# Performance work log

Hardware: AMD Instinct MI355X
Metric: run time of the kernel (lower is better)

## Reference

```python
import math
import jax, jax.numpy as jnp
from jax import lax
import numpy as np

D_MODEL = 1024
BATCH = 8
SEQ = 2048
DEPTH = 4
DEC_BATCH = 1
DEC_SEQ = 16384

N_Q_HEADS = 8
N_KV_HEADS = 2
Q_PER_KV = N_Q_HEADS // N_KV_HEADS
HEAD_DIM = D_MODEL // N_Q_HEADS
DIFF_DIM = HEAD_DIM // 2
D_FF = 2816
BLOCK_Q = 128
WINDOW = 128
GRID_W = 64
N_BUCKETS = 32
MAX_DISTANCE = 128
ROPE_THETA = 10000.0
EPS = 1e-6
N_SUBLAYERS = 3
N_BRANCH = 3
N_BIAS_HEADS = 2 * N_Q_HEADS
Q_W = N_Q_HEADS * HEAD_DIM
KV_W = N_KV_HEADS * HEAD_DIM
BRANCH_IN = Q_W + 2 * KV_W
W_IN_COLS = N_BRANCH * BRANCH_IN + N_BRANCH * D_MODEL
NEG = -1e30


F32 = jnp.float32


def rms_norm(x, g):
    x32 = x.astype(F32)
    y = x32 * lax.rsqrt(jnp.mean(x32 * x32, axis=-1, keepdims=True) + EPS)
    return (y * g.astype(F32)).astype(x.dtype)


def t5_bucket(rel):
    half = N_BUCKETS // 2
    max_exact = half // 2
    ret = jnp.where(rel > 0, half, 0)
    n = jnp.abs(rel)
    large = max_exact + (jnp.log(jnp.maximum(n, 1).astype(F32) / max_exact)
                         / math.log(MAX_DISTANCE / max_exact) * (half - max_exact)).astype(jnp.int32)
    large = jnp.minimum(large, half - 1)
    return ret + jnp.where(n < max_exact, n, large)


def axial_rope_tables(seq):
    rows = seq // GRID_W
    row = jnp.repeat(jnp.arange(rows), GRID_W).astype(F32)
    col = jnp.tile(jnp.arange(GRID_W), rows).astype(F32)
    nfreq = HEAD_DIM // 4
    inv = ROPE_THETA ** (-jnp.arange(nfreq, dtype=F32) / nfreq)
    ang_r = row[:, None] * inv
    ang_c = col[:, None] * inv
    ang = jnp.concatenate([ang_r, ang_r, ang_c, ang_c], axis=-1)
    return jnp.cos(ang), jnp.sin(ang)


def rotate_half(u):
    u1, u2 = jnp.split(u, 2, axis=-1)
    return jnp.concatenate([-u2, u1], axis=-1)


def apply_axial_rope(x, cos, sin):
    x32 = x.astype(F32)
    xr, xc = jnp.split(x32, 2, axis=-1)
    rot = jnp.concatenate([rotate_half(xr), rotate_half(xc)], axis=-1)
    return (x32 * cos[None, :, None, :] + rot * sin[None, :, None, :]).astype(x.dtype)


def to_blocks(q):
    b, s = q.shape[:2]
    return q.reshape(b, s // BLOCK_Q, BLOCK_Q, N_KV_HEADS, Q_PER_KV, -1).transpose(1, 0, 2, 3, 4, 5)


def from_blocks(o):
    nb, b = o.shape[:2]
    return o.transpose(1, 0, 2, 3, 4, 5).reshape(b, nb * BLOCK_Q, -1)


def axial_rope_attention(q, k, v, cos, sin):
    q = apply_axial_rope(q, cos, sin)
    k = apply_axial_rope(k, cos, sin)
    scale = HEAD_DIM ** -0.5

    def block(qb):
        sc = jnp.einsum('bqgrd,bkgd->bgrqk', qb, k).astype(F32) * scale
        p = jax.nn.softmax(sc, axis=-1).astype(v.dtype)
        return jnp.einsum('bgrqk,bkgd->bqgrd', p, v)

    return from_blocks(lax.map(block, to_blocks(q)))


def sink_window_attention(q, k, v, sink, bias_table):
    b, s = q.shape[:2]
    nb = s // BLOCK_Q
    pad = ((0, 0), (BLOCK_Q, BLOCK_Q), (0, 0), (0, 0))

    def band(t):
        tp = jnp.pad(t, pad).reshape(b, nb + 2, BLOCK_Q, N_KV_HEADS, HEAD_DIM)
        return jnp.concatenate([tp[:, :-2], tp[:, 1:-1], tp[:, 2:]], axis=2)

    kb, vb = band(k), band(v)
    qb = q.reshape(b, nb, BLOCK_Q, N_KV_HEADS, Q_PER_KV, HEAD_DIM)
    i = jnp.arange(BLOCK_Q)
    j = jnp.arange(3 * BLOCK_Q)
    rel = j[None, :] - BLOCK_Q - i[:, None]
    kpos = jnp.arange(nb)[:, None] * BLOCK_Q - BLOCK_Q + j[None, :]
    allowed = (jnp.abs(rel) <= WINDOW)[None] & ((kpos >= 0) & (kpos < s))[:, None, :]
    bias = bias_table[:, :N_Q_HEADS][t5_bucket(rel)]
    bias = bias.transpose(2, 0, 1).reshape(N_KV_HEADS, Q_PER_KV, BLOCK_Q, 3 * BLOCK_Q).astype(F32)
    scale = HEAD_DIM ** -0.5
    sc = jnp.einsum('bnqgrd,bnkgd->bngrqk', qb, kb).astype(F32) * scale + bias
    sc = jnp.where(allowed[None, :, None, None], sc, NEG)
    sink_col = jnp.broadcast_to(sink.astype(F32).reshape(N_KV_HEADS, Q_PER_KV, 1, 1), sc.shape[:-1] + (1,))
    p = jax.nn.softmax(jnp.concatenate([sc, sink_col], axis=-1), axis=-1)[..., :-1].astype(v.dtype)
    o = jnp.einsum('bngrqk,bnkgd->bnqgrd', p, vb)
    return o.reshape(b, s, -1)


def diff_attention(q, k, v, lam, lam_init, g_subln, bias_table):
    b, s = q.shape[:2]
    nb = s // BLOCK_Q
    q1, q2 = jnp.split(q, 2, axis=-1)
    k1, k2 = jnp.split(k, 2, axis=-1)
    scale = DIFF_DIM ** -0.5
    keypos = jnp.arange(s)
    table_c = bias_table[:, N_Q_HEADS:]

    def block(args):
        idx, q1b, q2b = args
        qpos = idx * BLOCK_Q + jnp.arange(BLOCK_Q)
        rel = keypos[None, :] - qpos[:, None]
        bias = table_c[t5_bucket(rel)]
        bias = bias.transpose(2, 0, 1).reshape(N_KV_HEADS, Q_PER_KV, BLOCK_Q, s).astype(F32)
        p1 = jax.nn.softmax(jnp.einsum('bqgrd,bkgd->bgrqk', q1b, k1).astype(F32) * scale + bias, axis=-1)
        p2 = jax.nn.softmax(jnp.einsum('bqgrd,bkgd->bgrqk', q2b, k2).astype(F32) * scale + bias, axis=-1)
        w = (p1 - lam * p2).astype(v.dtype)
        return jnp.einsum('bgrqk,bkgd->bqgrd', w, v)

    o = from_blocks(lax.map(block, (jnp.arange(nb), to_blocks(q1), to_blocks(q2))))
    o = rms_norm(o.reshape(b, s, N_Q_HEADS, HEAD_DIM), g_subln) * (1.0 - lam_init)
    return o.reshape(b, s, -1)


def swiglu(h, w_in_ff, w_out_ff):
    gate, up = jnp.split(h @ w_in_ff, 2, axis=-1)
    return (jax.nn.silu(gate) * up) @ w_out_ff


def trunk(x, c, p):
    b, s, _ = x.shape
    cos, sin = axial_rope_tables(s)
    split_idx = [int(v) for v in np.cumsum([Q_W, KV_W, KV_W] * N_BRANCH)]
    for l in range(DEPTH):
        mod = (jax.nn.silu(c) @ p['w_ada'][l] + p['b_ada'][l]).reshape(b, 3 * N_SUBLAYERS, 1, D_MODEL)

        def modulate(h, jj):
            return rms_norm(h, p['g_norm'][l, jj]) * (1.0 + mod[:, 3 * jj + 1]) + mod[:, 3 * jj]

        x = x + 0.5 * mod[:, 2] * swiglu(modulate(x, 0), p['w_ff_in'][l, 0], p['w_ff_out'][l, 0])

        n = modulate(x, 1)
        qa, ka, va, qb, kb, vb, qc, kc, vc, gates = jnp.split(n @ p['w_in'][l], split_idx, axis=-1)
        hq = (b, s, N_Q_HEADS, HEAD_DIM)
        hk = (b, s, N_KV_HEADS, HEAD_DIM)
        qa = rms_norm(qa.reshape(hq), p['g_qa'][l])
        ka = rms_norm(ka.reshape(hk), p['g_ka'][l])
        out_a = axial_rope_attention(qa, ka, va.reshape(hk), cos, sin)

        qb = rms_norm(qb.reshape(hq), p['g_qb'][l])
        kb = rms_norm(kb.reshape(hk), p['g_kb'][l])
        out_b = sink_window_attention(qb, kb, vb.reshape(hk), p['sink'][l], p['rel_bias'])

        qc = rms_norm(qc.reshape(b, s, N_Q_HEADS, 2, DIFF_DIM), p['g_qc'][l]).reshape(hq)
        kc = rms_norm(kc.reshape(b, s, N_KV_HEADS, 2, DIFF_DIM), p['g_kc'][l]).reshape(hk)
        lam_init = 0.8 - 0.6 * math.exp(-0.3 * l)
        lam = (jnp.exp(jnp.sum(p['lam_q1'][l].astype(F32) * p['lam_k1'][l].astype(F32)))
               - jnp.exp(jnp.sum(p['lam_q2'][l].astype(F32) * p['lam_k2'][l].astype(F32))) + lam_init)
        out_c = diff_attention(qc, kc, vc.reshape(hk), lam, lam_init, p['g_subln'][l], p['rel_bias'])

        g_a, g_b, g_c = jnp.split(jax.nn.sigmoid(gates), N_BRANCH, axis=-1)
        merged = g_a * out_a + g_b * out_b + g_c * out_c
        x = x + mod[:, 5] * (merged @ p['w_o'][l])

        x = x + 0.5 * mod[:, 8] * swiglu(modulate(x, 2), p['w_ff_in'][l, 1], p['w_ff_out'][l, 1])
    return x


def setup_inputs(seed: int = 0) -> dict:
    key = jax.random.key(seed)
    ks = jax.random.split(key, 24)

    def nrm(k, shape, scale):
        return jax.random.normal(k, shape, F32) * scale

    return {
        'x_prompt': nrm(ks[0], (BATCH, SEQ, D_MODEL), 1.0),
        'x_sample': nrm(ks[1], (DEC_BATCH, DEC_SEQ, D_MODEL), 1.0),
        'c_prompt': nrm(ks[2], (BATCH, D_MODEL), 1.0),
        'c_sample': nrm(ks[3], (DEC_BATCH, D_MODEL), 1.0),
        'w_ada': nrm(ks[4], (DEPTH, D_MODEL, 3 * N_SUBLAYERS * D_MODEL), 0.5 * D_MODEL ** -0.5),
        'b_ada': nrm(ks[5], (DEPTH, 3 * N_SUBLAYERS * D_MODEL), 0.02),
        'g_norm': 1.0 + nrm(ks[6], (DEPTH, N_SUBLAYERS, D_MODEL), 0.02),
        'w_ff_in': nrm(ks[7], (DEPTH, 2, D_MODEL, 2 * D_FF), D_MODEL ** -0.5),
        'w_ff_out': nrm(ks[8], (DEPTH, 2, D_FF, D_MODEL), D_FF ** -0.5),
        'w_in': nrm(ks[9], (DEPTH, D_MODEL, W_IN_COLS), D_MODEL ** -0.5),
        'w_o': nrm(ks[10], (DEPTH, D_MODEL, D_MODEL), D_MODEL ** -0.5),
        'g_qa': 1.0 + nrm(ks[11], (DEPTH, HEAD_DIM), 0.02),
        'g_ka': 1.0 + nrm(ks[12], (DEPTH, HEAD_DIM), 0.02),
        'g_qb': 1.0 + nrm(ks[13], (DEPTH, HEAD_DIM), 0.02),
        'g_kb': 1.0 + nrm(ks[14], (DEPTH, HEAD_DIM), 0.02),
        'g_qc': 1.0 + nrm(ks[15], (DEPTH, DIFF_DIM), 0.02),
        'g_kc': 1.0 + nrm(ks[16], (DEPTH, DIFF_DIM), 0.02),
        'sink': nrm(ks[17], (DEPTH, N_Q_HEADS), 0.5),
        'lam_q1': nrm(ks[18], (DEPTH, DIFF_DIM), 0.1),
        'lam_k1': nrm(ks[19], (DEPTH, DIFF_DIM), 0.1),
        'lam_q2': nrm(ks[20], (DEPTH, DIFF_DIM), 0.1),
        'lam_k2': nrm(ks[21], (DEPTH, DIFF_DIM), 0.1),
        'g_subln': 1.0 + nrm(ks[22], (DEPTH, HEAD_DIM), 0.02),
        'rel_bias': nrm(ks[23], (N_BUCKETS, N_BIAS_HEADS), 0.5),
    }


def reference(x_prompt, x_sample, c_prompt, c_sample, w_ada, b_ada, g_norm, w_ff_in, w_ff_out,
              w_in, w_o, g_qa, g_ka, g_qb, g_kb, g_qc, g_kc, sink, lam_q1, lam_k1, lam_q2, lam_k2,
              g_subln, rel_bias):
    params = dict(w_ada=w_ada, b_ada=b_ada, g_norm=g_norm, w_ff_in=w_ff_in, w_ff_out=w_ff_out,
                  w_in=w_in, w_o=w_o, g_qa=g_qa, g_ka=g_ka, g_qb=g_qb, g_kb=g_kb, g_qc=g_qc,
                  g_kc=g_kc, sink=sink, lam_q1=lam_q1, lam_k1=lam_k1, lam_q2=lam_q2, lam_k2=lam_k2,
                  g_subln=g_subln, rel_bias=rel_bias)
    y_prompt = trunk(x_prompt, c_prompt, params)
    y_sample = trunk(x_sample, c_sample, params)
    return (y_prompt, y_sample)
```

## Files before the change

### kernel.hip

```cpp
#include <hip/hip_runtime.h>
#include <hip/hip_bf16.h>
#include <hip/hip_cooperative_groups.h>
#include <cstdio>
#include <cstdint>
#define N_LAUNCH_MODE 1
namespace cg = cooperative_groups;

typedef unsigned short bf16_t;
typedef short bf16x8 __attribute__((ext_vector_type(8)));
typedef short s16x4 __attribute__((ext_vector_type(4)));
typedef float f32x4 __attribute__((ext_vector_type(4)));
typedef float f32x16 __attribute__((ext_vector_type(16)));
typedef unsigned u32x4 __attribute__((ext_vector_type(4)));
typedef unsigned u32x2 __attribute__((ext_vector_type(2)));
#define LAS __attribute__((address_space(3)))

constexpr int T_TOK = 32768, DM = 1024, DFF = 2816, NFF2 = 5632, WINC = 7680, QKVW = 4608, GW = 3072;
constexpr float EPS = 1e-6f, LOG2E = 1.4426950408889634f, NEGBIG = -1e30f;
constexpr size_t WB_FFIN0 = 0, WB_FFIN1 = 11534336, WB_FFOUT0 = 23068672, WB_FFOUT1 = 28835840, WB_WIN = 34603008, WB_WO = 50331648;
constexpr size_t WS_MOD = 52428800, WS_ROPE = 53755904, WS_LUT = 53821440, WS_LAM = 53854208, WS_XN = 53854464;
constexpr size_t WS_QKV = WS_XN + 67108864, WS_GATES = WS_QKV + 301989888, WS_PARK = WS_GATES + 201326592, WS_END = WS_PARK + 67108864;
constexpr int LDS_BYTES = 131072;

struct Params { const float* in[24]; float* out; unsigned char* ws; };

typedef __bf16 bf16v2 __attribute__((ext_vector_type(2)));
typedef float f32x2 __attribute__((ext_vector_type(2)));
__device__ __forceinline__ unsigned cvtpk(float lo, float hi) { f32x2 v = {lo, hi}; bf16v2 b = __builtin_convertvector(v, bf16v2); return __builtin_bit_cast(unsigned, b); }
__device__ __forceinline__ float bf_lo(unsigned u) { return __uint_as_float(u << 16); }
__device__ __forceinline__ float bf_hi(unsigned u) { return __uint_as_float(u & 0xffff0000u); }
__device__ __forceinline__ float bf2f(bf16_t v) { return __uint_as_float(((unsigned)v) << 16); }

namespace pg8 {
constexpr int BM = 256, BK = 64, HALF = 128, HTB = HALF * BK * 2, STAGE_BYTES = 8 * HTB, NXCD = 8, WGM = 8;
__device__ __forceinline__ int lds_byte(int r, int c) { const int st = (r >> 4) * 2 + (c >> 5), rr = r & 15, cc = c & 31, ob = rr * 64 + cc * 2; return st * 1024 + (ob ^ (((ob >> 9) & 1) << 5)); }
__device__ __forceinline__ void stage_rc(int b, int& R, int& C) { const int st = b / 1024, sb = b % 1024, swz = sb ^ (((sb >> 9) & 1) << 5); R = (st >> 1) * 16 + swz / 64; C = (st & 1) * 32 + (swz % 64) / 2; }
__device__ __forceinline__ int perm32(int rho) { const int n = rho >> 4, i = rho & 15; return 8 * (i >> 2) + 4 * n + (i & 3); }
struct Unit { int pm, pn; };
struct Gemm { const bf16_t* A; const bf16_t* Bt; int M, N, K; };
struct StaticOrder {
    int nM, nN, nwg, G, c;
    __device__ void init(int M, int N, int G_, int c_) { nM = M / BM; nN = N / BM; nwg = nM * nN; G = G_; c = c_; }
    __device__ bool next(int i, Unit& u) const {
        const long L = (long)i * G + c; if (L >= nwg) return false;
        int wgid = (int)L; { const int q = nwg / NXCD, r = nwg % NXCD, xcd = wgid % NXCD, off = wgid / NXCD; wgid = (xcd < r ? xcd * (q + 1) : r * (q + 1) + (xcd - r) * q) + off; }
        const int nig = WGM * nN, gid = wgid / nig, fm = gid * WGM, gsz = (nM - fm) < WGM ? (nM - fm) : WGM;
        u.pm = fm + ((wgid % nig) % gsz); u.pn = (wgid % nig) / gsz; return true;
    }
};

template <class Epi>
__device__ __forceinline__ void gemm_phase(LAS unsigned char* lds, const Gemm g, const StaticOrder& S, const Epi& E) {
    int tid_ = threadIdx.x; asm volatile("" : "+v"(tid_));
    const int tid = tid_, wid = __builtin_amdgcn_readfirstlane(tid >> 6), lane = tid & 63, wr = wid >> 2, wc = wid & 3, fr = lane & 15, fq = lane >> 4;
    const int K = g.K, nt = K / BK;
    unsigned voffA[2], voffB[2];
#pragma unroll
    for (int i = 0; i < 2; ++i) { int R, C; stage_rc(tid * 16 + i * 8192, R, C); const int Rb = Epi::PERM ? ((R & ~31) + perm32(R & 31)) : R;
        voffA[i] = (unsigned)(R * K + C) * 2u; voffB[i] = (unsigned)(Rb * K + C) * 2u; }
    const size_t kstep = (size_t)(BK * 2);
    const size_t hstep = (size_t)HALF * K * 2;
    const size_t tstep = 2 * hstep;
    const unsigned ldsw = (unsigned)wid * 1024u;
    const int aoff = lds_byte(wr * 64 + fr, fq * 8), boff = lds_byte(wc * 32 + fr, fq * 8);
#define PG8_SA(b, h) (((b) * 2 + (h)) * HTB)
#define PG8_SB(b, h) ((4 + (b) * 2 + (h)) * HTB)
#define PG8_STAGE(bufoff, gbase, voff) do { _Pragma("unroll") for (int _i = 0; _i < 2; ++_i) \
        __builtin_amdgcn_global_load_lds((const unsigned*)((const char*)(gbase) + (voff)[_i]), (LAS unsigned*)(lds + (bufoff) + ldsw + _i * 8192), 16, 0, 0); } while (0)
#define PG8_LDA(dst, b, h) do { _Pragma("unroll") for (int m = 0; m < 4; ++m) _Pragma("unroll") for (int k = 0; k < 2; ++k) dst[m][k] = *(const LAS bf16x8*)(lds + PG8_SA(b, h) + aoff + m * 2048 + k * 1024); } while (0)
#define PG8_LDB(dst, b, h) do { _Pragma("unroll") for (int n = 0; n < 2; ++n) _Pragma("unroll") for (int k = 0; k < 2; ++k) dst[n][k] = *(const LAS bf16x8*)(lds + PG8_SB(b, h) + boff + n * 2048 + k * 1024); } while (0)
#define PG8_MMA(ai, bj, At, Bt) do { __builtin_amdgcn_s_setprio(1); _Pragma("unroll") for (int m = 0; m < 4; ++m) _Pragma("unroll") for (int n = 0; n < 2; ++n) _Pragma("unroll") for (int k = 0; k < 2; ++k) \
        acc[ai][bj][m][n] = __builtin_amdgcn_mfma_f32_16x16x32_bf16(Bt[n][k], At[m][k], acc[ai][bj][m][n], 0, 0, 0); __builtin_amdgcn_s_setprio(0); } while (0)
#define PG8_WAIT_V(n) asm volatile("s_waitcnt vmcnt(" #n ")" ::: "memory")
#define PG8_WAIT_L(n) asm volatile("s_waitcnt lgkmcnt(" #n ")" ::: "memory")
#define PG8_BAR __builtin_amdgcn_s_barrier()
#define PG8_SCHED __builtin_amdgcn_sched_barrier(0)
    Unit cur, nxt; int ui = 0;
    if (!S.next(0, cur)) return;
    f32x4 acc[2][2][4][2];
#pragma unroll
    for (int a = 0; a < 2; ++a)
#pragma unroll
        for (int b = 0; b < 2; ++b)
#pragma unroll
            for (int m = 0; m < 4; ++m)
#pragma unroll
                for (int n = 0; n < 2; ++n) acc[a][b][m][n] = (f32x4){0.f, 0.f, 0.f, 0.f};
    bf16x8 At[4][2], B0[2][2], B1[2][2];
    const char* cA = (const char*)g.A + (size_t)cur.pm * tstep; const char* cB = (const char*)g.Bt + (size_t)cur.pn * tstep;
    PG8_STAGE(PG8_SB(0, 0), cB, voffB); PG8_STAGE(PG8_SA(0, 0), cA, voffA); PG8_STAGE(PG8_SB(0, 1), cB + hstep, voffB); PG8_STAGE(PG8_SA(0, 1), cA + hstep, voffA);
    if (wr == 1) PG8_BAR;
    PG8_WAIT_V(4); PG8_BAR;
    PG8_STAGE(PG8_SB(1, 0), cB + kstep, voffB); PG8_STAGE(PG8_SA(1, 0), cA + kstep, voffA); PG8_STAGE(PG8_SB(1, 1), cB + hstep + kstep, voffB);
    PG8_WAIT_V(6); PG8_BAR;
    for (;;) {
        const bool has_next = S.next(ui + 1, nxt);
        const char* nA = has_next ? (const char*)g.A + (size_t)nxt.pm * tstep : cA; const char* nB = has_next ? (const char*)g.Bt + (size_t)nxt.pn * tstep : cB;
        for (int t = 0; t < nt; t += 2) {
            const bool last = (t == nt - 2);
            const char* a1 = cA + (size_t)(t + 1) * kstep;
            const char* a2 = last ? nA : cA + (size_t)(t + 2) * kstep; const char* b2 = last ? nB : cB + (size_t)(t + 2) * kstep;
            const char* a3 = a2 + kstep; const char* b3 = b2 + kstep;
            PG8_LDB(B0, 0, 0); PG8_SCHED; PG8_LDA(At, 0, 0); PG8_STAGE(PG8_SA(1, 1), a1 + hstep, voffA);
            PG8_WAIT_L(8); PG8_BAR; PG8_WAIT_L(0); PG8_MMA(0, 0, At, B0); PG8_BAR; PG8_SCHED;
            PG8_LDB(B1, 0, 1); PG8_STAGE(PG8_SB(0, 0), b2, voffB);
            PG8_BAR; PG8_WAIT_L(0); PG8_MMA(0, 1, At, B1); PG8_BAR;
            PG8_LDA(At, 0, 1); PG8_STAGE(PG8_SA(0, 0), a2, voffA);
            PG8_BAR; PG8_WAIT_L(0); PG8_MMA(1, 0, At, B0); PG8_BAR; PG8_SCHED;
            PG8_STAGE(PG8_SB(0, 1), b2 + hstep, voffB);
            PG8_WAIT_V(6); PG8_BAR; PG8_MMA(1, 1, At, B1); PG8_BAR;
            PG8_LDB(B0, 1, 0); PG8_SCHED; PG8_LDA(At, 1, 0); PG8_STAGE(PG8_SA(0, 1), a2 + hstep, voffA);
            PG8_WAIT_L(8); PG8_BAR; PG8_WAIT_L(0); PG8_MMA(0, 0, At, B0); PG8_BAR; PG8_SCHED;
            PG8_LDB(B1, 1, 1); PG8_STAGE(PG8_SB(1, 0), b3, voffB);
            PG8_BAR; PG8_WAIT_L(0); PG8_MMA(0, 1, At, B1); PG8_BAR;
            PG8_LDA(At, 1, 1); PG8_STAGE(PG8_SA(1, 0), a3, voffA);
            PG8_BAR; PG8_WAIT_L(0); PG8_MMA(1, 0, At, B0); PG8_BAR; PG8_SCHED;
            PG8_STAGE(PG8_SB(1, 1), b3 + hstep, voffB);
            PG8_WAIT_V(6); PG8_BAR; PG8_MMA(1, 1, At, B1); PG8_BAR;
        }
        E(acc, cur, wr, wc, fr, fq);
        if (!has_next) break;
#pragma unroll
        for (int a = 0; a < 2; ++a)
#pragma unroll
            for (int b = 0; b < 2; ++b)
#pragma unroll
                for (int m = 0; m < 4; ++m)
#pragma unroll
                    for (int n = 0; n < 2; ++n) acc[a][b][m][n] = (f32x4){0.f, 0.f, 0.f, 0.f};
        cur = nxt; cA = nA; cB = nB; ++ui;
    }
    PG8_WAIT_V(0);
    if (wr == 0) PG8_BAR;
    PG8_BAR;
#undef PG8_SA
#undef PG8_SB
#undef PG8_STAGE
#undef PG8_LDA
#undef PG8_LDB
#undef PG8_MMA
#undef PG8_WAIT_V
#undef PG8_WAIT_L
#undef PG8_BAR
#undef PG8_SCHED
}

__device__ __forceinline__ float silu_f(float g) { return g * __builtin_amdgcn_rcpf(1.f + __expf(-g)); }
__device__ __forceinline__ float sigm_f(float g) { return __builtin_amdgcn_rcpf(1.f + __expf(-g)); }
struct EpiSwiGLU {
    static constexpr bool PERM = true;
    bf16_t* H;
    __device__ __forceinline__ void operator()(const f32x4 (&acc)[2][2][4][2], const Unit& u, int wr, int wc, int fr, int fq) const {
        const int row0 = u.pm * BM + wr * 64 + fr, col0 = u.pn * 128 + wc * 32 + 8 * fq;
#pragma unroll
        for (int ai = 0; ai < 2; ++ai)
#pragma unroll
            for (int m = 0; m < 4; ++m) { bf16_t* rowp = H + (size_t)(row0 + ai * HALF + m * 16) * DFF + col0;
                const f32x4 g0 = acc[ai][0][m][0], g1 = acc[ai][0][m][1], u0 = acc[ai][1][m][0], u1 = acc[ai][1][m][1];
                u32x4 w; w.x = cvtpk(silu_f(g0[0]) * u0[0], silu_f(g0[1]) * u0[1]); w.y = cvtpk(silu_f(g0[2]) * u0[2], silu_f(g0[3]) * u0[3]);
                w.z = cvtpk(silu_f(g1[0]) * u1[0], silu_f(g1[1]) * u1[1]); w.w = cvtpk(silu_f(g1[2]) * u1[2], silu_f(g1[3]) * u1[3]);
                *(u32x4*)rowp = w; }
    }
};
struct EpiResid {
    static constexpr bool PERM = false;
    float* X; const float* modg; float gs;
    __device__ __forceinline__ void operator()(const f32x4 (&acc)[2][2][4][2], const Unit& u, int wr, int wc, int fr, int fq) const {
        const int row0 = u.pm * BM + wr * 64 + fr, col0 = u.pn * BM + wc * 32 + 4 * fq;
        const int bi = u.pm < 64 ? (u.pm >> 3) : 8;
        const float* mg = modg + (size_t)bi * 9216 + col0;
        f32x4 gv[2][2];
#pragma unroll
        for (int bj = 0; bj < 2; ++bj)
#pragma unroll
            for (int n = 0; n < 2; ++n) gv[bj][n] = *(const f32x4*)(mg + bj * HALF + n * 16) * gs;
// ... 289 lines not shown
    for (size_t i = (size_t)bid * 512 + tid; i < 2 * n4; i += (size_t)nb * 512) o[i] = i < n4 ? s0[i] : s1[i - n4];
  }
  {
    float* rope = (float*)(p.ws + WS_ROPE);
    for (int i = bid * 512 + tid; i < 256 * 32; i += nb * 512) { const int pos = i >> 5, f = i & 31;
      const float inv = powf(10000.f, -(float)f / 32.f); const float ang = (float)pos * inv; rope[2 * i] = cosf(ang); rope[2 * i + 1] = sinf(ang); }
    float* lut = (float*)(p.ws + WS_LUT);
    for (int i = bid * 512 + tid; i < 16 * 259; i += nb * 512) { const int hh = i / 259, e = i % 259; int rel = e - 129; float v;
      if (hh < 8) { v = (rel < -128 || rel > 128) ? NEGBIG : p.in[23][t5bucket(rel) * 16 + hh] * LOG2E; }
      else { rel = rel < -128 ? -128 : (rel > 128 ? 128 : rel); v = p.in[23][t5bucket(rel) * 16 + hh] * LOG2E; }
      lut[i] = v; }
    if (bid == 0 && tid < 4) { const int l = tid; float s1 = 0.f, s2 = 0.f;
      for (int i = 0; i < 64; ++i) { s1 += p.in[18][l * 64 + i] * p.in[19][l * 64 + i]; s2 += p.in[20][l * 64 + i] * p.in[21][l * 64 + i]; }
      const float lam_init = 0.8f - 0.6f * expf(-0.3f * (float)l);
      float* lam = (float*)(p.ws + WS_LAM); lam[2 * l] = expf(s1) - expf(s2) + lam_init; lam[2 * l + 1] = 1.f - lam_init; }
  }
  {
    float* sc = (float*)shm; float* red = sc + 9 * 1024;
    for (int i = tid; i < 9 * 1024; i += 512) { const float c = i < 8192 ? p.in[2][i] : p.in[3][i - 8192]; sc[i] = c / (1.f + expf(-c)); }
    __syncthreads();
    float* mod = (float*)(p.ws + WS_MOD);
    for (int task = bid; task < 576; task += nb) {
      const int l = task / 144, j0 = (task % 144) * 64;
      const float* w = p.in[4] + (size_t)l * 1024 * 9216 + j0 + lane;
      float a0 = 0, a1 = 0, a2 = 0, a3 = 0, a4 = 0, a5 = 0, a6 = 0, a7 = 0, a8 = 0;
#pragma unroll 16
      for (int k = wid * 128; k < wid * 128 + 128; ++k) { const float wv = w[(size_t)k * 9216];
        a0 += sc[k] * wv; a1 += sc[1024 + k] * wv; a2 += sc[2048 + k] * wv; a3 += sc[3072 + k] * wv; a4 += sc[4096 + k] * wv;
        a5 += sc[5120 + k] * wv; a6 += sc[6144 + k] * wv; a7 += sc[7168 + k] * wv; a8 += sc[8192 + k] * wv; }
      float* rw = red + wid * 9 * 64 + lane;
      rw[0] = a0; rw[64] = a1; rw[128] = a2; rw[192] = a3; rw[256] = a4; rw[320] = a5; rw[384] = a6; rw[448] = a7; rw[512] = a8;
      __syncthreads();
      for (int i = tid; i < 9 * 64; i += 512) { const int b = i >> 6, ln = i & 63; float s = 0.f;
#pragma unroll
        for (int w8 = 0; w8 < 8; ++w8) s += red[w8 * 9 * 64 + b * 64 + ln];
        mod[((size_t)l * 9 + b) * 9216 + j0 + ln] = s + p.in[5][l * 9216 + j0 + ln]; }
      __syncthreads();
    }
  }
}

__device__ __forceinline__ void phase_convert(const Params& p, int l, unsigned char* shm) {
  float* tile = (float*)shm;
  int tid_ = threadIdx.x; asm volatile("" : "+v"(tid_)); const int tid = tid_;
  for (int q = blockIdx.x; q < 6400; q += gridDim.x) {
    const float* W; bf16_t* Bt; int N, K, k0, n0d, n0s;
    if (q < 2816) { const int i = q / 1408, qq = q % 1408; W = p.in[7] + (size_t)(l * 2 + i) * 1024 * 5632; Bt = (bf16_t*)(p.ws + (i ? WB_FFIN1 : WB_FFIN0)); N = 5632; K = 1024;
      k0 = (qq & 15) * 64; n0d = (qq >> 4) * 64; n0s = ((n0d >> 7) & 1) * 2816 + (n0d >> 8) * 128 + (n0d & 127); }
    else if (q < 4224) { const int i = (q - 2816) / 704, qq = (q - 2816) % 704; W = p.in[8] + (size_t)(l * 2 + i) * 2816 * 1024; Bt = (bf16_t*)(p.ws + (i ? WB_FFOUT1 : WB_FFOUT0)); N = 1024; K = 2816;
      k0 = (qq % 44) * 64; n0d = (qq / 44) * 64; n0s = n0d; }
    else if (q < 6144) { const int qq = q - 4224; W = p.in[9] + (size_t)l * 1024 * 7680; Bt = (bf16_t*)(p.ws + WB_WIN); N = 7680; K = 1024;
      k0 = (qq & 15) * 64; n0d = (qq >> 4) * 64; n0s = n0d; }
    else { const int qq = q - 6144; W = p.in[10] + (size_t)l * 1024 * 1024; Bt = (bf16_t*)(p.ws + WB_WO); N = 1024; K = 1024;
      k0 = (qq & 15) * 64; n0d = (qq >> 4) * 64; n0s = n0d; }
    { const int nl = tid & 63, ks = tid >> 6;
#pragma unroll
      for (int i = 0; i < 8; ++i) { const int k = ks + 8 * i; tile[nl * 65 + k] = W[(size_t)(k0 + k) * N + n0s + nl]; } }
    __syncthreads();
    { const int n = tid >> 3, kc = (tid & 7) * 8; const float* tr = tile + n * 65 + kc;
      u32x4 w; w.x = cvtpk(tr[0], tr[1]); w.y = cvtpk(tr[2], tr[3]); w.z = cvtpk(tr[4], tr[5]); w.w = cvtpk(tr[6], tr[7]);
      *(u32x4*)(Bt + (size_t)(n0d + n) * K + k0 + kc) = w; }
    __syncthreads();
  }
}

__device__ __forceinline__ void phase_norm(const float* __restrict__ x, const float* __restrict__ g, const float* __restrict__ modl, int jj, bf16_t* __restrict__ xn) {
  int tid_ = threadIdx.x; asm volatile("" : "+v"(tid_)); const int tid = tid_, wid = tid >> 6, lane = tid & 63;
  for (int row = blockIdx.x * 8 + wid; row < T_TOK; row += gridDim.x * 8) {
    const int bi = row < 16384 ? (row >> 11) : 8;
    const float* shift = modl + (size_t)bi * 9216 + (3 * jj) * 1024; const float* scale = shift + 1024;
    const float4* xr = (const float4*)(x + (size_t)row * DM);
    float4 v[4]; float ss = 0.f;
#pragma unroll
    for (int i = 0; i < 4; ++i) { v[i] = xr[lane + 64 * i]; ss += v[i].x * v[i].x + v[i].y * v[i].y + v[i].z * v[i].z + v[i].w * v[i].w; }
    ss = wave_sum(ss);
    const float rs = rsqrtf(ss * (1.f / 1024.f) + EPS);
#pragma unroll
    for (int i = 0; i < 4; ++i) { const int c4 = lane + 64 * i;
      const float4 gg = ((const float4*)g)[c4], sc = ((const float4*)scale)[c4], sh = ((const float4*)shift)[c4];
      const float y0 = v[i].x * rs * gg.x * (1.f + sc.x) + sh.x, y1 = v[i].y * rs * gg.y * (1.f + sc.y) + sh.y;
      const float y2 = v[i].z * rs * gg.z * (1.f + sc.z) + sh.z, y3 = v[i].w * rs * gg.w * (1.f + sc.w) + sh.w;
      u32x2 w; w.x = cvtpk(y0, y1); w.y = cvtpk(y2, y3);
      *(u32x2*)(xn + (size_t)row * DM + c4 * 4) = w; }
  }
}

__device__ __forceinline__ void phase_qknorm(const Params& p, int l) {
  bf16_t* qkv = (bf16_t*)(p.ws + WS_QKV); const float* rope = (const float*)(p.ws + WS_ROPE);
  int tid_ = threadIdx.x; asm volatile("" : "+v"(tid_)); const int tid = tid_, wid = tid >> 6, lane = tid & 63;
  f32x2 gq[3], gk[3];
  gq[0] = *(const f32x2*)(p.in[11] + l * 128 + 2 * lane); gk[0] = *(const f32x2*)(p.in[12] + l * 128 + 2 * lane);
  gq[1] = *(const f32x2*)(p.in[13] + l * 128 + 2 * lane); gk[1] = *(const f32x2*)(p.in[14] + l * 128 + 2 * lane);
  gq[2] = *(const f32x2*)(p.in[15] + l * 64 + ((2 * lane) & 63)); gk[2] = *(const f32x2*)(p.in[16] + l * 64 + ((2 * lane) & 63));
  const float sg = (lane & 16) ? 1.f : -1.f;
  for (int tok = blockIdx.x * 8 + wid; tok < T_TOK; tok += gridDim.x * 8) {
    unsigned* base = (unsigned*)(qkv + (size_t)tok * QKVW) + lane;
    unsigned u[30];
#pragma unroll
    for (int s = 0; s < 30; ++s) u[s] = base[((s / 10) * 1536 + (s % 10) * 128) / 2];
    const int sp = tok < 16384 ? (tok & 2047) : (tok - 16384);
    const int pos = lane < 32 ? (sp >> 6) : (sp & 63);
    const f32x4 cs = *(const f32x4*)(rope + (size_t)(pos * 32 + ((2 * lane) & 31)) * 2);
#pragma unroll
    for (int s = 0; s < 30; ++s) {
      const int br = s / 10, hs = s % 10;
      float a = bf_lo(u[s]), b = bf_hi(u[s]);
      float ss = a * a + b * b;
      ss += __shfl_xor(ss, 1); ss += __shfl_xor(ss, 2); ss += __shfl_xor(ss, 4); ss += __shfl_xor(ss, 8); ss += __shfl_xor(ss, 16);
      float rs;
      if (br < 2) { ss += __shfl_xor(ss, 32); rs = rsqrtf(ss * (1.f / 128.f) + EPS); }
      else rs = rsqrtf(ss * (1.f / 64.f) + EPS);
      const f32x2 g = hs < 8 ? gq[br] : gk[br];
      a = a * rs * g[0]; b = b * rs * g[1];
      if (br == 0) {
        const float pa = __shfl_xor(a, 16), pb = __shfl_xor(b, 16);
        a = a * cs[0] + sg * pa * cs[1]; b = b * cs[2] + sg * pb * cs[3];
      }
      base[(br * 1536 + hs * 128) / 2] = cvtpk(a, b);
    }
  }
}

__device__ __forceinline__ void phase_attn(const Params& p, int l, unsigned char* shm) {
  const bf16_t* qkv = (const bf16_t*)(p.ws + WS_QKV); const bf16_t* gates = (const bf16_t*)(p.ws + WS_GATES);
  bf16_t* merged = (bf16_t*)(p.ws + WS_XN);
  const float* lutall = (const float*)(p.ws + WS_LUT); const float* lamp = (const float*)(p.ws + WS_LAM);
  AttnEpi E; E.park = (float*)(p.ws + WS_PARK) + (size_t)blockIdx.x * 65536; E.gsub = p.in[22] + l * 128; E.lam = lamp[2 * l]; E.oml = lamp[2 * l + 1];
  for (int it = blockIdx.x; it < 1024; it += gridDim.x) {
    int S, tok0, h, qb;
    if (it < 512) { S = 16384; tok0 = 16384; h = it & 7; qb = it >> 3; }
    else { const int j = it - 512; S = 2048; h = j & 7; qb = (j >> 3) & 7; tok0 = (j >> 6) * 2048; }
    const int g = h >> 2, q0 = qb * 256;
    const bf16_t* rowQ = qkv + (size_t)(tok0 + q0) * QKVW; const bf16_t* seqK = qkv + (size_t)tok0 * QKVW;
    const bf16_t* grow = gates + (size_t)(tok0 + q0) * GW + h * 128;
    E.merged = merged + (size_t)(tok0 + q0) * DM + h * 128; E.sinkl2 = p.in[17][l * 8 + h] * LOG2E;
    E.gate = grow;
    attn_body<0>(rowQ + h * 128, seqK + 1024 + g * 128, seqK + 1280 + g * 128, S / 64, 0, (char*)shm, lutall, E);
    { const int t_lo = max(0, 4 * qb - 2), t_hi = min(S / 64, 4 * qb + 6);
      const bf16_t* kb = seqK + (size_t)t_lo * 64 * QKVW;
      E.gate = grow + 1024;
      attn_body<1>(rowQ + 1536 + h * 128, kb + 2560 + g * 128, kb + 2816 + g * 128, t_hi - t_lo, t_lo * 64 - q0, (char*)shm, lutall + h * 259, E); }
    E.gate = grow + 2048;
    attn_body<2>(rowQ + 3072 + h * 128, seqK + 4096 + g * 128, seqK + 4352 + g * 128, S / 64, -q0, (char*)shm, lutall + (8 + h) * 259, E);
    attn_body<3>(rowQ + 3072 + h * 128 + 64, seqK + 4096 + g * 128, seqK + 4352 + g * 128, S / 64, -q0, (char*)shm, lutall + (8 + h) * 259, E);
  }
}

__device__ __forceinline__ void gsync(cg::grid_group& g) {
  asm volatile("s_waitcnt vmcnt(0) lgkmcnt(0)" ::: "memory");
  g.sync();
  __builtin_amdgcn_fence(__ATOMIC_ACQUIRE, "agent");
  asm volatile("s_waitcnt vmcnt(0)" ::: "memory");
}
constexpr int N_PHASES = 45;
__global__ void __launch_bounds__(512) mega_fwd(Params p, int ph_lo, int ph_hi) {
  extern __shared__ __attribute__((aligned(16))) unsigned char shm[];
  cg::grid_group grid = cg::this_grid();
  LAS unsigned char* lds3 = (LAS unsigned char*)shm;
  float* X = p.out;
  bf16_t* XN = (bf16_t*)(p.ws + WS_XN); bf16_t* Hb = (bf16_t*)(p.ws + WS_QKV);
  pg8::StaticOrder S;
#pragma unroll 1
  for (int ph = ph_lo; ph < ph_hi; ++ph) {
    if (ph == 0) { phase_setup(p, shm); }
    else {
      const int l = (ph - 1) / 11, k = (ph - 1) % 11;
      const float* modl = (const float*)(p.ws + WS_MOD) + (size_t)l * 9 * 9216;
      if (k == 0 || k == 3 || k == 8) {
        if (k == 0) phase_convert(p, l, shm);
        const int jj = k == 0 ? 0 : (k == 3 ? 1 : 2);
        phase_norm(X, p.in[6] + (size_t)(l * 3 + jj) * 1024, modl, jj, XN);
      } else if (k == 1 || k == 9) {
        pg8::Gemm g{XN, (const bf16_t*)(p.ws + (k == 9 ? WB_FFIN1 : WB_FFIN0)), T_TOK, NFF2, DM};
        S.init(T_TOK, NFF2, gridDim.x, blockIdx.x); pg8::EpiSwiGLU E{Hb}; pg8::gemm_phase(lds3, g, S, E);
      } else if (k == 2 || k == 10 || k == 7) {
        const bool wo = (k == 7);
        pg8::Gemm g{wo ? XN : Hb, (const bf16_t*)(p.ws + (wo ? WB_WO : (k == 10 ? WB_FFOUT1 : WB_FFOUT0))), T_TOK, DM, wo ? DM : DFF};
        S.init(T_TOK, DM, gridDim.x, blockIdx.x); pg8::EpiResid E{X, modl + (wo ? 5 : (k == 10 ? 8 : 2)) * 1024, wo ? 1.0f : 0.5f}; pg8::gemm_phase(lds3, g, S, E);
      } else if (k == 4) {
        pg8::Gemm g{XN, (const bf16_t*)(p.ws + WB_WIN), T_TOK, WINC, DM};
        S.init(T_TOK, WINC, gridDim.x, blockIdx.x); pg8::EpiQKV E{(bf16_t*)(p.ws + WS_QKV), (bf16_t*)(p.ws + WS_GATES)}; pg8::gemm_phase(lds3, g, S, E);
      } else if (k == 5) { phase_qknorm(p, l); }
      else { phase_attn(p, l, shm); }
    }
    if (ph + 1 < ph_hi) gsync(grid);
  }
}

#ifndef N_LAUNCH_MODE
#define N_LAUNCH_MODE 1
#endif
extern "C" void kernel_launch(void* const* d_in, const int* in_sizes, int n_in, void* d_out, int out_size, void* d_ws, size_t ws_size, hipStream_t stream) {
  static int grid = 0;
  if (grid == 0) {
    if (n_in != 24 || out_size != T_TOK * DM || ws_size < WS_END) { fprintf(stderr, "kernel_launch: unexpected shapes (n_in %d out %d ws %zu need %zu)\n", n_in, out_size, ws_size, (size_t)WS_END); grid = -1; return; }
    int dev = 0, cus = 0, per_cu = 0;
    (void)hipGetDevice(&dev); (void)hipDeviceGetAttribute(&cus, hipDeviceAttributeMultiprocessorCount, dev);
    if (hipFuncSetAttribute((const void*)mega_fwd, hipFuncAttributeMaxDynamicSharedMemorySize, LDS_BYTES) != hipSuccess) { fprintf(stderr, "kernel_launch: hipFuncSetAttribute failed\n"); grid = -1; return; }
    if (hipOccupancyMaxActiveBlocksPerMultiprocessor(&per_cu, (const void*)mega_fwd, 512, LDS_BYTES) != hipSuccess || per_cu < 1) { fprintf(stderr, "kernel_launch: occupancy query gave %d\n", per_cu); per_cu = 1; }
    (void)hipGetLastError();
    grid = cus;
  }
  if (grid < 0) return;
  Params p{};
  for (int i = 0; i < 24; ++i) p.in[i] = (const float*)d_in[i];
  p.out = (float*)d_out; p.ws = (unsigned char*)d_ws;
#if N_LAUNCH_MODE == 1
  int lo = 0, hi = N_PHASES;
  void* args[] = {&p, &lo, &hi};
  hipError_t e = hipLaunchCooperativeKernel((const void*)mega_fwd, dim3(grid), dim3(512), args, LDS_BYTES, stream);
  if (e != hipSuccess) fprintf(stderr, "kernel_launch: cooperative launch failed: %s (grid %d)\n", hipGetErrorString(e), grid);
#else
  for (int ph = 0; ph < N_PHASES; ++ph) hipLaunchKernelGGL(mega_fwd, dim3(grid), dim3(512), LDS_BYTES, stream, p, ph, ph + 1);
#endif
}
```

Measured before the change: 24.95 ms.

## Replace cooperative grid sync with hierarchical per-XCD atomic barrier

Swaps the cooperative-groups grid.sync between phases for a custom two-level barrier. Blocks first count arrivals per XCD using the hardware XCC id, then one leader per XCD joins a top-level counter with generation flags. Counts are discovered once after the first grid sync and cached in LDS. The goal is to cut the cost of global barrier contention across the 44 phase boundaries. In exchange it adds spin-timeout escape logic, a workspace region for barrier counters, and the risk of memory-ordering or correctness problems.

```diff
diff --git a/kernel.hip b/kernel.hip
--- a/kernel.hip
+++ b/kernel.hip
@@ -20,7 +20,8 @@
 constexpr size_t WB_FFIN0 = 0, WB_FFIN1 = 11534336, WB_FFOUT0 = 23068672, WB_FFOUT1 = 28835840, WB_WIN = 34603008, WB_WO = 50331648;
 constexpr size_t WS_MOD = 52428800, WS_ROPE = 53755904, WS_LUT = 53821440, WS_LAM = 53854208, WS_XN = 53854464;
 constexpr size_t WS_QKV = WS_XN + 67108864, WS_GATES = WS_QKV + 301989888, WS_PARK = WS_GATES + 201326592, WS_END = WS_PARK + 67108864;
-constexpr int LDS_BYTES = 131072;
+constexpr size_t WS_BAR = WS_END, WS_END2 = WS_END + 16384;
+constexpr int LDS_BYTES = 131072 + 16;
 
 struct Params { const float* in[24]; float* out; unsigned char* ws; };
 
@@ -616,6 +617,67 @@
   __builtin_amdgcn_fence(__ATOMIC_ACQUIRE, "agent");
   asm volatile("s_waitcnt vmcnt(0)" ::: "memory");
 }
+#define XB_TMO      128
+#define XB_XCNT(j)  (256  + 64 * (j))
+#define XB_XSUB(j)  (1280 + 64 * (j))
+#define XB_XGEN(j)  (2304 + 64 * (j))
+#define XB_TOP      3328
+#define XB_TOPGEN   3392
+#define XCD_BAR_WORDS 3456
+#define XB_SPIN_CAP (1u << 22)
+__device__ __forceinline__ unsigned xb_ld(unsigned* p)              { return __hip_atomic_load(p, __ATOMIC_RELAXED, __HIP_MEMORY_SCOPE_AGENT); }
+__device__ __forceinline__ unsigned xb_add(unsigned* p, unsigned v) { return __hip_atomic_fetch_add(p, v, __ATOMIC_RELAXED, __HIP_MEMORY_SCOPE_AGENT); }
+__device__ __forceinline__ unsigned xb_xcc_id() { return (unsigned)__builtin_amdgcn_s_getreg((3 << 11) | 20) & 0xFu; }
+#define XB_SPIN(cond, bar) do { unsigned _sp = 0; while (cond) { __builtin_amdgcn_s_sleep(1); \
+    if ((++_sp & 255u) == 0u) { if (xb_ld(&(bar)[XB_TMO])) break; if (_sp > XB_SPIN_CAP) { atomicAdd(&(bar)[XB_TMO], 1u); break; } } } } while (0)
+struct XcdBarrier { unsigned* bar; unsigned x; volatile LAS unsigned* st; };
+__device__ __forceinline__ XcdBarrier xcd_barrier_post(unsigned* bar, volatile LAS unsigned* st) {
+    XcdBarrier b; b.bar = bar; b.x = xb_xcc_id(); b.st = st;
+    if (threadIdx.x == 0) (void)xb_add(&bar[XB_XCNT(b.x)], 1u);
+    return b;
+}
+__device__ __forceinline__ void xcd_barrier_complete(unsigned* bar, unsigned x, unsigned& nloc, unsigned& nx) {
+    const unsigned G = gridDim.x * gridDim.y * gridDim.z;
+    unsigned sum, cnt, mine, sp = 0u;
+    for (;;) {
+        sum = 0u; cnt = 0u; mine = 0u;
+#pragma unroll
+        for (unsigned j = 0; j < 16; ++j) { const unsigned c = xb_ld(&bar[XB_XCNT(j)]); sum += c; cnt += (c > 0u) ? 1u : 0u; mine = (j == x) ? c : mine; }
+        if (sum == G) break;
+        __builtin_amdgcn_s_sleep(1);
+        if ((++sp & 255u) == 0u) { if (xb_ld(&bar[XB_TMO])) break; if (sp > XB_SPIN_CAP) { atomicAdd(&bar[XB_TMO], 1u); break; } }
+    }
+    nloc = mine > 0u ? mine : 1u; nx = cnt > 0u ? cnt : 1u;
+}
+__device__ __forceinline__ void xcd_barrier(const XcdBarrier& b) {
+    asm volatile("s_waitcnt vmcnt(0)" ::: "memory");
+    __syncthreads();
+    if (threadIdx.x == 0) {
+        unsigned* bar = b.bar;
+        __builtin_amdgcn_s_waitcnt(0);
+        unsigned nloc = b.st[0], nx = b.st[1];
+        if (nloc == 0u) { xcd_barrier_complete(bar, b.x, nloc, nx); b.st[0] = nloc; b.st[1] = nx; }
+        const unsigned old = xb_add(&bar[XB_XSUB(b.x)], 1u);
+        const unsigned gen = old / nloc;
+        if (old + 1u == (gen + 1u) * nloc) {
+            __builtin_amdgcn_fence(__ATOMIC_RELEASE, "agent");
+            asm volatile("s_waitcnt vmcnt(0)" ::: "memory");
+            const unsigned og = xb_add(&bar[XB_TOP], 1u);
+            const unsigned tg = og / nx;
+            if (og + 1u == (tg + 1u) * nx) xb_add(&bar[XB_TOPGEN], 1u);
+            else XB_SPIN(xb_ld(&bar[XB_TOPGEN]) == tg, bar);
+            __builtin_amdgcn_fence(__ATOMIC_ACQUIRE, "agent");
+            xb_add(&bar[XB_XGEN(b.x)], 1u);
+            asm volatile("s_waitcnt vmcnt(0)" ::: "memory");
+        } else {
+            XB_SPIN(xb_ld(&bar[XB_XGEN(b.x)]) == gen, bar);
+            __builtin_amdgcn_fence(__ATOMIC_ACQUIRE, "agent");
+            asm volatile("s_waitcnt vmcnt(0)" ::: "memory");
+        }
+    }
+    __syncthreads();
+}
+
 constexpr int N_PHASES = 45;
 __global__ void __launch_bounds__(512) mega_fwd(Params p, int ph_lo, int ph_hi) {
   extern __shared__ __attribute__((aligned(16))) unsigned char shm[];
@@ -624,9 +686,14 @@
   float* X = p.out;
   bf16_t* XN = (bf16_t*)(p.ws + WS_XN); bf16_t* Hb = (bf16_t*)(p.ws + WS_QKV);
   pg8::StaticOrder S;
+  volatile LAS unsigned* xst = (volatile LAS unsigned*)(lds3 + 131072);
+  if (threadIdx.x == 0) { xst[0] = 0u; xst[1] = 0u; }
+  unsigned* xbar = (unsigned*)(p.ws + WS_BAR);
+  XcdBarrier xb; xb.bar = xbar; xb.x = 0u; xb.st = xst;
 #pragma unroll 1
   for (int ph = ph_lo; ph < ph_hi; ++ph) {
-    if (ph == 0) { phase_setup(p, shm); }
+    if (ph == 0) { if (blockIdx.x == 0) for (int i = threadIdx.x; i < XCD_BAR_WORDS; i += 512) xbar[i] = 0u;
+      phase_setup(p, shm); }
     else {
       const int l = (ph - 1) / 11, k = (ph - 1) % 11;
       const float* modl = (const float*)(p.ws + WS_MOD) + (size_t)l * 9 * 9216;
@@ -647,7 +714,10 @@
       } else if (k == 5) { phase_qknorm(p, l); }
       else { phase_attn(p, l, shm); }
     }
-    if (ph + 1 < ph_hi) gsync(grid);
+    if (ph + 1 < ph_hi) {
+      if (ph == 0) { gsync(grid); xb = xcd_barrier_post(xbar, xst); }
+      else xcd_barrier(xb);
+    }
   }
 }
 
@@ -657,7 +727,7 @@
 extern "C" void kernel_launch(void* const* d_in, const int* in_sizes, int n_in, void* d_out, int out_size, void* d_ws, size_t ws_size, hipStream_t stream) {
   static int grid = 0;
   if (grid == 0) {
-    if (n_in != 24 || out_size != T_TOK * DM || ws_size < WS_END) { fprintf(stderr, "kernel_launch: unexpected shapes (n_in %d out %d ws %zu need %zu)\n", n_in, out_size, ws_size, (size_t)WS_END); grid = -1; return; }
+    if (n_in != 24 || out_size != T_TOK * DM || ws_size < WS_END2) { fprintf(stderr, "kernel_launch: unexpected shapes (n_in %d out %d ws %zu need %zu)\n", n_in, out_size, ws_size, (size_t)WS_END2); grid = -1; return; }
     int dev = 0, cus = 0, per_cu = 0;
     (void)hipGetDevice(&dev); (void)hipDeviceGetAttribute(&cus, hipDeviceAttributeMultiprocessorCount, dev);
     if (hipFuncSetAttribute((const void*)mega_fwd, hipFuncAttributeMaxDynamicSharedMemorySize, LDS_BYTES) != hipSuccess) { fprintf(stderr, "kernel_launch: hipFuncSetAttribute failed\n"); grid = -1; return; }
```

After: 24.28 ms. 2.7% less time.
